# Kernel tuning notes

Hardware: AMD Instinct MI355X
Metric: run time of the kernel (lower is better)

The kernel has to match this reference:

```python
"""Hybrid bidirectional encoder trunk (2 layers) applied to two request groups with shared weights.

Each layer (Hymba-style parallel head groups, Conformer macaron, adaLN conditioning):
  x += 1/2 * g1 * FFN1(mod1(RMSNorm(x)))
  x += g2 * W_out[ norm_A(convmixer) || norm_B(spatial-gating mixer) ] (both from ONE W_in of mod2(RMSNorm(x)))
  x += 1/2 * g3 * FFN2(mod3(RMSNorm(x)))
then one final RMSNorm.
Inputs : x_prompt (BATCH, SEQ, D_MODEL), x_sample (DEC_BATCH, DEC_SEQ, D_MODEL),
         c_prompt (BATCH, D_MODEL), c_sample (DEC_BATCH, D_MODEL), weights.
Outputs: (y_prompt (BATCH, SEQ, D_MODEL), y_sample (DEC_BATCH, DEC_SEQ, D_MODEL)).
"""
import jax, jax.numpy as jnp
from jax import lax

D_MODEL = 1024
BATCH = 8
SEQ = 4096
DEPTH = 2
DEC_BATCH = 2
DEC_SEQ = 16384

HEAD_DIM = 64
N_HEADS_CONV = 8
N_HEADS_SG = 8
D_CONV = N_HEADS_CONV * HEAD_DIM
D_SG = N_HEADS_SG * HEAD_DIM
D_MIX = D_CONV + D_SG
D_IN = 3 * D_CONV + 2 * D_SG
CONV_WIDTH = 3
CHUNK = 128
D_FF = 2816
N_MOD = 9
EPS = 1e-6


def rms_norm(x, g):
    xf = x.astype(jnp.float32)
    y = xf * lax.rsqrt(jnp.mean(xf * xf, axis=-1, keepdims=True) + EPS)
    return (y * g.astype(jnp.float32)).astype(x.dtype)


def layer_norm(x, g):
    xf = x.astype(jnp.float32)
    mu = jnp.mean(xf, axis=-1, keepdims=True)
    d = xf - mu
    y = d * lax.rsqrt(jnp.mean(d * d, axis=-1, keepdims=True) + EPS)
    return (y * g.astype(jnp.float32)).astype(x.dtype)


def swiglu(h, w1, w2):
    gate, up = jnp.split(h @ w1, 2, axis=-1)
    return (jax.nn.silu(gate) * up) @ w2


def centred_depthwise_conv3(h, w):
    hp = jnp.pad(h, ((0, 0), (1, 1), (0, 0)))
    return hp[:, :-2] * w[0] + hp[:, 1:-1] * w[1] + hp[:, 2:] * w[2]


def token_mixing(h, w_in, conv_w, sg_norm_g, sg_ws, sg_bs, grp_norm_g, w_out):
    bsz, seq, _ = h.shape
    z = h @ w_in
    b_gate = z[..., :D_CONV]
    c_gate = z[..., D_CONV:2 * D_CONV]
    x_in = z[..., 2 * D_CONV:3 * D_CONV]
    uv = jax.nn.gelu(z[..., 3 * D_CONV:], approximate=False)
    y_a = b_gate * centred_depthwise_conv3(c_gate * x_in, conv_w)
    u, v = uv[..., :D_SG], uv[..., D_SG:]
    v = layer_norm(v, sg_norm_g)
    vc = v.reshape(bsz, seq // CHUNK, CHUNK, N_HEADS_SG, HEAD_DIM)
    sv = jnp.einsum('hpq,bnqhd->bnphd', sg_ws, vc) + sg_bs.T[None, None, :, :, None]
    y_b = u * sv.reshape(bsz, seq, D_SG)
    y = jnp.concatenate([rms_norm(y_a, grp_norm_g[:D_CONV]),
                         rms_norm(y_b, grp_norm_g[D_CONV:])], axis=-1)
    return y @ w_out


def trunk(x, c, ada_w, ada_b, norm_g, ffn_w1, ffn_w2, mix_w_in, conv_w,
          sg_norm_g, sg_ws, sg_bs, grp_norm_g, mix_w_out, final_g):
    bsz = x.shape[0]
    sc = jax.nn.silu(c)
    for l in range(DEPTH):
        mod = (sc @ ada_w[l] + ada_b[l]).reshape(bsz, N_MOD, 1, D_MODEL)

        def modulate(t, k):
            return rms_norm(t, norm_g[l, k]) * (1 + mod[:, 3 * k + 1]) + mod[:, 3 * k]

        x = x + 0.5 * mod[:, 2] * swiglu(modulate(x, 0), ffn_w1[l, 0], ffn_w2[l, 0])
        x = x + mod[:, 5] * token_mixing(modulate(x, 1), mix_w_in[l], conv_w[l], sg_norm_g[l],
                                         sg_ws[l], sg_bs[l], grp_norm_g[l], mix_w_out[l])
        x = x + 0.5 * mod[:, 8] * swiglu(modulate(x, 2), ffn_w1[l, 1], ffn_w2[l, 1])
    return rms_norm(x, final_g)


def setup_inputs(seed: int = 0) -> dict:
    key = jax.random.key(seed)
    ks = jax.random.split(key, 20)
    f32 = jnp.float32
    nrm = lambda k, s, sc: jax.random.normal(k, s, f32) * sc
    return {
        "x_prompt": nrm(ks[0], (BATCH, SEQ, D_MODEL), 1.0),
        "x_sample": nrm(ks[1], (DEC_BATCH, DEC_SEQ, D_MODEL), 1.0),
        "c_prompt": nrm(ks[2], (BATCH, D_MODEL), 1.0),
        "c_sample": nrm(ks[3], (DEC_BATCH, D_MODEL), 1.0),
        "ada_w": nrm(ks[4], (DEPTH, D_MODEL, N_MOD * D_MODEL), 0.5 * D_MODEL ** -0.5),
        "ada_b": nrm(ks[5], (DEPTH, N_MOD * D_MODEL), 0.01),
        "norm_g": 1.0 + nrm(ks[6], (DEPTH, 3, D_MODEL), 0.02),
        "ffn_w1": nrm(ks[7], (DEPTH, 2, D_MODEL, 2 * D_FF), D_MODEL ** -0.5),
        "ffn_w2": nrm(ks[8], (DEPTH, 2, D_FF, D_MODEL), D_FF ** -0.5),
        "mix_w_in": nrm(ks[9], (DEPTH, D_MODEL, D_IN), D_MODEL ** -0.5),
        "conv_w": nrm(ks[10], (DEPTH, CONV_WIDTH, D_CONV), CONV_WIDTH ** -0.5),
        "sg_norm_g": 1.0 + nrm(ks[11], (DEPTH, D_SG), 0.02),
        "sg_ws": nrm(ks[12], (DEPTH, N_HEADS_SG, CHUNK, CHUNK), CHUNK ** -0.5),
        "sg_bs": 1.0 + nrm(ks[13], (DEPTH, N_HEADS_SG, CHUNK), 0.01),
        "grp_norm_g": 1.0 + nrm(ks[14], (DEPTH, D_MIX), 0.02),
        "mix_w_out": nrm(ks[15], (DEPTH, D_MIX, D_MODEL), D_MIX ** -0.5),
        "final_g": 1.0 + nrm(ks[16], (D_MODEL,), 0.02),
    }


def reference(x_prompt, x_sample, c_prompt, c_sample, ada_w, ada_b, norm_g, ffn_w1, ffn_w2,
              mix_w_in, conv_w, sg_norm_g, sg_ws, sg_bs, grp_norm_g, mix_w_out, final_g):
    y_prompt = trunk(x_prompt, c_prompt, ada_w, ada_b, norm_g, ffn_w1, ffn_w2, mix_w_in, conv_w,
                     sg_norm_g, sg_ws, sg_bs, grp_norm_g, mix_w_out, final_g)
    y_sample = trunk(x_sample, c_sample, ada_w, ada_b, norm_g, ffn_w1, ffn_w2, mix_w_in, conv_w,
                     sg_norm_g, sg_ws, sg_bs, grp_norm_g, mix_w_out, final_g)
    return (y_prompt, y_sample)
```

## Files before the change

### kernel.hip

```cpp
#include <hip/hip_runtime.h>
#include <hip/hip_cooperative_groups.h>
#include <cstdio>
#include <cstdint>
namespace cg = cooperative_groups;

#ifndef MK_PROBE
#define MK_PROBE 0
#endif
#ifndef MK_ONE_LAUNCH
#define MK_ONE_LAUNCH 1
#endif

constexpr int D = 1024, FF = 2816, NUP = 2 * FF, DIN = 2560, ZW = 2048;
constexpr int MTOT = 65536, MP = 32768;
constexpr int NBATCH = 10, NMOD = 9 * D;
constexpr float EPS = 1e-6f;
constexpr int NWAVES = 8, NTHREADS = 512;
constexpr int NPHASES = 25;

constexpr size_t MiB = 1u << 20;
constexpr size_t WS_MOD = 1 * MiB;
constexpr size_t WS_GM = 2 * MiB;
constexpr size_t WS_SV = 3 * MiB;
constexpr size_t WS_RSS = 5 * MiB;
// ... 204 lines not shown
}
struct EpiUp {
    static constexpr bool PERM = true;
    bf16_t* H; const float* rss; const float* S; int rowbase;
    __device__ __forceinline__ void operator()(const f32x4 (&acc)[2][2][4][2], const pg8::Unit& u, int wr, int wc, int fr_, int fq_) const {
        const int lane_ = pg8::lane_id_v(); const int fr = lane_ & 15, fq = lane_ >> 4;
        const int lrow0 = u.pm * 256 + wr * 64 + fr;
        const int b = batch_of(rowbase + u.pm * 256);
        const float* Sb = S + (size_t)b * NUP + u.pn * 256 + wc * 32 + 8 * fq;
        f32x4 sv[2][2];
#pragma unroll
        for (int bj = 0; bj < 2; ++bj)
#pragma unroll
            for (int n = 0; n < 2; ++n) sv[bj][n] = *(const f32x4*)(Sb + bj * 128 + 4 * n);
        float rs8[8]; rows_rstd8(rss, rowbase + lrow0, fq, rs8);
        const int hcol = u.pn * 128 + wc * 32 + 8 * fq;
#pragma unroll
        for (int ai = 0; ai < 2; ++ai)
#pragma unroll
            for (int m = 0; m < 4; ++m) {
                const int lr = lrow0 + ai * 128 + m * 16;
                const float rs = rs8[ai * 4 + m];
                const f32x4 g0 = acc[ai][0][m][0] * rs + sv[0][0], g1 = acc[ai][0][m][1] * rs + sv[0][1];
                const f32x4 u0 = acc[ai][1][m][0] * rs + sv[1][0], u1 = acc[ai][1][m][1] * rs + sv[1][1];
                const f32x2 ha = pg8::silu_mul_pk((f32x2){g0[0], g0[1]}, (f32x2){u0[0], u0[1]}), hb = pg8::silu_mul_pk((f32x2){g0[2], g0[3]}, (f32x2){u0[2], u0[3]});
                const f32x2 hc = pg8::silu_mul_pk((f32x2){g1[0], g1[1]}, (f32x2){u1[0], u1[1]}), hd = pg8::silu_mul_pk((f32x2){g1[2], g1[3]}, (f32x2){u1[2], u1[3]});
                u32x4 w; w.x = cvt_pk_bf16(ha.x, ha.y); w.y = cvt_pk_bf16(hb.x, hb.y); w.z = cvt_pk_bf16(hc.x, hc.y); w.w = cvt_pk_bf16(hd.x, hd.y);
                *(u32x4*)(H + (size_t)lr * FF + hcol) = w;
            }
    }
};

#ifndef RES_DEPTH
#define RES_DEPTH 3
#endif
struct EpiRes {
    static constexpr bool PERM = false;
    const float* xp; const float* xs; int first;
    float* out; bf16_t* xg; float* rss; const float* gate; const float* gm; float coef; int rowbase; int dostore;
    __device__ __forceinline__ void operator()(const f32x4 (&acc)[2][2][4][2], const pg8::Unit& u, int wr, int wc, int fr_, int fq_) const {
        const int lane_ = pg8::lane_id_v(); const int fr = lane_ & 15, fq = lane_ >> 4;
        const int grow0 = rowbase + u.pm * 256 + wr * 64 + fr;
        const int b = batch_of(rowbase + u.pm * 256);
        const int col0 = u.pn * 256 + wc * 32 + 4 * fq;
        const float* rp0 = (first ? (grow0 < MP ? xp + (size_t)grow0 * D : xs + (size_t)(grow0 - MP) * D) : out + (size_t)grow0 * D) + col0;
        f32x4 xi[RES_DEPTH][4];
#pragma unroll
        for (int r = 0; r < RES_DEPTH; ++r)
#pragma unroll
            for (int q = 0; q < 4; ++q) xi[r][q] = *(const f32x4*)(rp0 + (size_t)((r >> 2) * 128 + (r & 3) * 16) * D + (q >> 1) * 128 + (q & 1) * 16);
        const float* gp = gate + (size_t)b * NMOD + col0;
        f32x4 gv[2][2], mv[2][2];
#pragma unroll
        for (int bj = 0; bj < 2; ++bj)
#pragma unroll
            for (int n = 0; n < 2; ++n) { gv[bj][n] = *(const f32x4*)(gp + bj * 128 + n * 16) * coef;
                mv[bj][n] = gm ? *(const f32x4*)(gm + b * D + col0 + bj * 128 + n * 16) : (f32x4){0.f, 0.f, 0.f, 0.f}; }
#pragma unroll
        for (int r = 0; r < 8; ++r) {
            const int ai = r >> 2, m = r & 3;
            const int grow = grow0 + ai * 128 + m * 16;
            f32x4 xo[4];
#pragma unroll
            for (int q = 0; q < 4; ++q) xo[q] = xi[r % RES_DEPTH][q] + gv[q >> 1][q & 1] * acc[ai][q >> 1][m][q & 1];
            if (r + RES_DEPTH < 8) {
                const int r2 = r + RES_DEPTH;
#pragma unroll
                for (int q = 0; q < 4; ++q) xi[r % RES_DEPTH][q] = *(const f32x4*)(rp0 + (size_t)((r2 >> 2) * 128 + (r2 & 3) * 16) * D + (q >> 1) * 128 + (q & 1) * 16);
            }
            float ss = 0.f;
#pragma unroll
            for (int q = 0; q < 4; ++q) {
                const int c = col0 + (q >> 1) * 128 + (q & 1) * 16;
                if (dostore) *(f32x4*)(out + (size_t)grow * D + c) = xo[q];
                ss += (xo[q][0] * xo[q][0] + xo[q][1] * xo[q][1]) + (xo[q][2] * xo[q][2] + xo[q][3] * xo[q][3]);
                if (gm && dostore) { const f32x4 o = xo[q] * mv[q >> 1][q & 1]; u32x2 w; w.x = cvt_pk_bf16(o[0], o[1]); w.y = cvt_pk_bf16(o[2], o[3]); *(u32x2*)(xg + (size_t)grow * D + c) = w; }
            }
            ss += __shfl_xor(ss, 16); ss += __shfl_xor(ss, 32);
            if (fq == 0 && dostore) rss[(size_t)grow * 16 + u.pn * 4 + wc] = ss;
        }
    }
};

struct EpiMixIn {
    static constexpr bool PERM = true;
    bf16_t* Z; const float* rss; const float* S; float* vst;
    __device__ __forceinline__ void operator()(const f32x4 (&acc)[2][2][4][2], const pg8::Unit& u, int wr, int wc, int fr_, int fq_) const {
        const int lane_ = pg8::lane_id_v(); const int fr = lane_ & 15, fq = lane_ >> 4;
        const int row0 = u.pm * 256 + wr * 64 + fr;
        const int b = batch_of(u.pm * 256);
        const float* Sb = S + (size_t)b * DIN + u.pn * 256 + wc * 32 + 8 * fq;
        f32x4 sv[2][2];
#pragma unroll
        for (int bj = 0; bj < 2; ++bj)
#pragma unroll
            for (int n = 0; n < 2; ++n) sv[bj][n] = *(const f32x4*)(Sb + bj * 128 + 4 * n);
        float rs8[8]; rows_rstd8(rss, row0, fq, rs8);
        const int pn = u.pn;
        const int lc = wc * 32 + 8 * fq;
#pragma unroll
        for (int ai = 0; ai < 2; ++ai)
#pragma unroll
            for (int m = 0; m < 4; ++m) {
                const int row = row0 + ai * 128 + m * 16;
                const float rs = rs8[ai * 4 + m];
                f32x4 v00 = acc[ai][0][m][0] * rs + sv[0][0], v01 = acc[ai][0][m][1] * rs + sv[0][1];
                f32x4 v10 = acc[ai][1][m][0] * rs + sv[1][0], v11 = acc[ai][1][m][1] * rs + sv[1][1];
                bf16_t* zr = Z + (size_t)row * ZW;
                if (pn >= 2 && pn < 6) {
                    const f32x4 o0 = v00 * v10, o1 = v01 * v11;
                    u32x4 w; w.x = cvt_pk_bf16(o0[0], o0[1]); w.y = cvt_pk_bf16(o0[2], o0[3]); w.z = cvt_pk_bf16(o1[0], o1[1]); w.w = cvt_pk_bf16(o1[2], o1[3]);
                    *(u32x4*)(zr + 1024 + (pn - 2) * 128 + lc) = w;
                } else {
                    int cbase = pn * 256;
                    if (pn >= 6) {
                        v00 = pg8::gelu4(v00); v01 = pg8::gelu4(v01); v10 = pg8::gelu4(v10); v11 = pg8::gelu4(v11);
                        cbase = pn < 8 ? 512 + (pn - 6) * 256 : 1536 + (pn - 8) * 256;
                    }
                    u32x4 w0, w1;
                    w0.x = cvt_pk_bf16(v00[0], v00[1]); w0.y = cvt_pk_bf16(v00[2], v00[3]); w0.z = cvt_pk_bf16(v01[0], v01[1]); w0.w = cvt_pk_bf16(v01[2], v01[3]);
                    w1.x = cvt_pk_bf16(v10[0], v10[1]); w1.y = cvt_pk_bf16(v10[2], v10[3]); w1.z = cvt_pk_bf16(v11[0], v11[1]); w1.w = cvt_pk_bf16(v11[2], v11[3]);
                    *(u32x4*)(zr + cbase + lc) = w0;
                    *(u32x4*)(zr + cbase + 128 + lc) = w1;
                    if (pn >= 8) {
                        const f32x4 s4 = (v00 + v01) + (v10 + v11);
                        const f32x4 q4 = (v00 * v00 + v01 * v01) + (v10 * v10 + v11 * v11);
                        float s1 = (s4[0] + s4[1]) + (s4[2] + s4[3]), s2 = (q4[0] + q4[1]) + (q4[2] + q4[3]);
                        s1 += __shfl_xor(s1, 16); s1 += __shfl_xor(s1, 32); s2 += __shfl_xor(s2, 16); s2 += __shfl_xor(s2, 32);
                        if (fq == 0) *(f32x2*)(vst + (size_t)row * 16 + ((pn - 8) * 4 + wc) * 2) = (f32x2){s1, s2};
                    }
                }
            }
    }
};

struct Args {
    const float* xp; const float* xs; const float* cp; const float* cs; const float* ada_w; const float* ada_b; const float* norm_g;
    const float* ffn_w1; const float* ffn_w2; const float* mix_w_in; const float* conv_w; const float* sg_norm_g; const float* sg_ws;
    const float* sg_bs; const float* grp_g; const float* mix_w_out; const float* final_g;
    float* out; unsigned char* ws; int ph_lo, ph_hi;
};

__device__ __forceinline__ unsigned f2bf(float f) { unsigned u = __float_as_uint(f); return (u + 0x7fffu + ((u >> 16) & 1u)) >> 16; }
__device__ __forceinline__ unsigned pk2(float lo, float hi) { return f2bf(lo) | (f2bf(hi) << 16); }

__device__ __forceinline__ int map_col(int mode, int s) {
    if (mode == 1) { const int bj = s >= FF ? 1 : 0, h = s - bj * FF; return 256 * (h >> 7) + 128 * bj + (h & 127); }
    if (mode == 2) { if (s >= 512 && s < 1024) { const int q = s - 512; return 512 + 256 * (q >> 7) + (q & 127); }
                     if (s >= 1024 && s < 1536) { const int q = s - 1024; return 512 + 256 * (q >> 7) + 128 + (q & 127); } }
    return s;
}
__device__ __forceinline__ void transpose_item(const float* W, int K, int N, bf16_t* WT, int mode, LAS float* scr, int item, int lane) {
    const int nblk = N / 32, kb = item / nblk, nb = item % nblk, k0 = 64 * kb, n0 = 32 * nb, dn0 = map_col(mode, n0);
#pragma unroll 8
    for (int i = 0; i < 32; ++i) { const int kk = 2 * i + (lane >> 5); scr[kk * 33 + (lane & 31)] = W[(size_t)(k0 + kk) * N + n0 + (lane & 31)]; }
    asm volatile("s_waitcnt lgkmcnt(0)" ::: "memory");
    const int c = lane & 7;
#pragma unroll
    for (int j = 0; j < 4; ++j) { const int n = (lane >> 3) + 8 * j; const LAS float* s = scr + (8 * c) * 33 + n;
        u32x4 o; o.x = pk2(s[0 * 33], s[1 * 33]); o.y = pk2(s[2 * 33], s[3 * 33]); o.z = pk2(s[4 * 33], s[5 * 33]); o.w = pk2(s[6 * 33], s[7 * 33]);
        *(u32x4*)(WT + (size_t)(dn0 + n) * K + k0 + 8 * c) = o; }
    asm volatile("s_waitcnt lgkmcnt(0)" ::: "memory");
}

__device__ __forceinline__ void phase_p0a(const Args& a, LAS unsigned char* lds, int bid, int G, int wave) {
    const int lane = pg8::lane_id_v(), tid = wave * 64 + lane;
    LAS float* sc = (LAS float*)lds;
    LAS float* scr = (LAS float*)(lds + 49152 + wave * 10240);
    float* mod = (float*)(a.ws + WS_MOD);
    if (bid < 288) {
        for (int i = tid; i < NBATCH * D; i += NTHREADS) { const int b = i >> 10, k = i & 1023; const float c = b < 8 ? a.cp[b * D + k] : a.cs[(b - 8) * D + k]; sc[i] = c / (1.0f + __expf(-c)); }
        __syncthreads();
        for (int it = bid; it < 288; it += G) {
            const int l = it / 144, n0 = (it % 144) * 64;
            const float* W = a.ada_w + (size_t)l * D * NMOD + n0 + lane;
            float acc[NBATCH];
#pragma unroll
            for (int b = 0; b < NBATCH; ++b) acc[b] = 0.f;
#pragma unroll 8
            for (int kk = 0; kk < 128; ++kk) { const int k = wave * 128 + kk; const float w = W[(size_t)k * NMOD];
#pragma unroll
                for (int b = 0; b < NBATCH; ++b) acc[b] += sc[b * D + k] * w; }
#pragma unroll
            for (int b = 0; b < NBATCH; ++b) scr[b * 64 + lane] = acc[b];
            __syncthreads();
            for (int i = tid; i < NBATCH * 64; i += NTHREADS) { const int b = i >> 6, c = i & 63; float s = 0.f;
#pragma unroll
                for (int w = 0; w < NWAVES; ++w) s += ((LAS float*)(lds + 49152 + w * 10240))[b * 64 + c];
                mod[((size_t)l * NBATCH + b) * NMOD + n0 + c] = s + a.ada_b[(size_t)l * NMOD + n0 + c]; }
            __syncthreads();
        }
    }
    const int gw = bid * NWAVES + wave, NGW = G * NWAVES;
    constexpr int I_W1 = (D / 64) * (NUP / 32), I_W2 = (FF / 64) * (D / 32), I_WIN = (D / 64) * (DIN / 32), I_WOUT = (D / 64) * (D / 32);
    constexpr int NITEMS = 4 * I_W1 + 4 * I_W2 + 2 * I_WIN + 2 * I_WOUT;
    for (int it = gw; it < NITEMS; it += NGW) {
        int r = it;
        if (r < 4 * I_W1) { const int mi = r / I_W1; transpose_item(a.ffn_w1 + (size_t)mi * D * NUP, D, NUP, (bf16_t*)(a.ws + WS_W1T) + (size_t)mi * NUP * D, 1, scr, r % I_W1, lane); continue; } r -= 4 * I_W1;
        if (r < 4 * I_W2) { const int mi = r / I_W2; transpose_item(a.ffn_w2 + (size_t)mi * FF * D, FF, D, (bf16_t*)(a.ws + WS_W2T) + (size_t)mi * D * FF, 0, scr, r % I_W2, lane); continue; } r -= 4 * I_W2;
        if (r < 2 * I_WIN) { const int mi = r / I_WIN; transpose_item(a.mix_w_in + (size_t)mi * D * DIN, D, DIN, (bf16_t*)(a.ws + WS_WINT) + (size_t)mi * DIN * D, 2, scr, r % I_WIN, lane); continue; } r -= 2 * I_WIN;
        { const int mi = r / I_WOUT; transpose_item(a.mix_w_out + (size_t)mi * D * D, D, D, (bf16_t*)(a.ws + WS_WOUTT) + (size_t)mi * D * D, 0, scr, r % I_WOUT, lane); }
    }
    { const f32x4* src = (const f32x4*)a.sg_ws; u32x2* dst = (u32x2*)(a.ws + WS_WSG);
      for (int i = bid * NTHREADS + tid; i < 2 * 8 * 128 * 128 / 4; i += G * NTHREADS) { const f32x4 v = src[i]; u32x2 w; w.x = pk2(v[0], v[1]); w.y = pk2(v[2], v[3]); dst[i] = w; } }
}

__device__ __forceinline__ void phase_p0b(const Args& a, LAS unsigned char* lds, int bid, int G, int wave) {
    const int lane = pg8::lane_id_v(), tid = wave * 64 + lane;
    const float* mod = (const float*)(a.ws + WS_MOD);
    float* gmt = (float*)(a.ws + WS_GM);
    for (int i = bid * NTHREADS + tid; i < 6 * NBATCH * D; i += G * NTHREADS) {
        const int d = i & 1023, b = (i >> 10) % NBATCH, lk = i / (NBATCH * D), l = lk / 3, k = lk % 3;
        gmt[i] = a.norm_g[(l * 3 + k) * D + d] * (1.0f + mod[((size_t)l * NBATCH + b) * NMOD + (3 * k + 1) * D + d]);
    }
    const int gw = bid * NWAVES + wave, NGW = G * NWAVES;
    LAS float* sh = (LAS float*)lds;
    for (int lk = 0; lk < 6; ++lk) {
        const int l = lk / 3, k = lk % 3;
        const int Nk = (k == 1) ? DIN : NUP;
        const bf16_t* WT = (k == 1) ? (const bf16_t*)(a.ws + WS_WINT) + (size_t)l * DIN * D : (const bf16_t*)(a.ws + WS_W1T) + (size_t)(l * 2 + (k == 2 ? 1 : 0)) * NUP * D;
        float* Sout = (float*)(a.ws + WS_SV) + (size_t)l * SV_LAYER + (k == 0 ? 0 : (k == 1 ? NBATCH * NUP : NBATCH * (NUP + DIN)));
        __syncthreads();
        for (int i = tid; i < NBATCH * D; i += NTHREADS) { const int b = i >> 10, d = i & 1023; sh[i] = mod[((size_t)l * NBATCH + b) * NMOD + (3 * k) * D + d]; }
        __syncthreads();
        for (int p = gw; p < Nk; p += NGW) {
            const u32x4 w0 = *(const u32x4*)(WT + (size_t)p * D + 8 * lane), w1 = *(const u32x4*)(WT + (size_t)p * D + 512 + 8 * lane);
            float wf[16];
#pragma unroll
            for (int j = 0; j < 4; ++j) { wf[2 * j] = bf_lo(w0[j]); wf[2 * j + 1] = bf_hi(w0[j]); wf[8 + 2 * j] = bf_lo(w1[j]); wf[8 + 2 * j + 1] = bf_hi(w1[j]); }
            float res = 0.f;
#pragma unroll
            for (int b = 0; b < NBATCH; ++b) {
                const LAS f32x4* s0 = (const LAS f32x4*)(sh + b * D + 8 * lane); const LAS f32x4* s1 = (const LAS f32x4*)(sh + b * D + 512 + 8 * lane);
                const f32x4 a0 = s0[0], a1 = s0[1], a2 = s1[0], a3 = s1[1];
                float s = 0.f;
#pragma unroll
                for (int j = 0; j < 4; ++j) s += a0[j] * wf[j] + a1[j] * wf[4 + j] + a2[j] * wf[8 + j] + a3[j] * wf[12 + j];
                s = wave_sum(s);
                if (lane == b) res = s;
            }
            if (lane < NBATCH) Sout[(size_t)lane * Nk + p] = res;
        }
    }
    const float* gm0 = nullptr; (void)gm0;
    bf16_t* xg = (bf16_t*)(a.ws + WS_XG); float* rss = (float*)(a.ws + WS_RSS);
    for (int r = gw; r < MTOT; r += NGW) {
        const int b = batch_of(r);
        const float* xr = r < MP ? a.xp + (size_t)r * D : a.xs + (size_t)(r - MP) * D;
        float ss = 0.f; f32x4 v[4];
#pragma unroll
        for (int j = 0; j < 4; ++j) { v[j] = *(const f32x4*)(xr + 4 * lane + 256 * j); ss += (v[j][0] * v[j][0] + v[j][1] * v[j][1]) + (v[j][2] * v[j][2] + v[j][3] * v[j][3]); }
        ss = wave_sum(ss);
        if (lane < 16) rss[(size_t)r * 16 + lane] = lane == 0 ? ss : 0.f;
#pragma unroll
        for (int j = 0; j < 4; ++j) { const int d = 4 * lane + 256 * j;
            const f32x4 g = *(const f32x4*)(a.norm_g + d); const f32x4 sc = *(const f32x4*)(mod + (size_t)b * NMOD + D + d);
            const f32x4 o = v[j] * (g * (sc + 1.0f));
            u32x2 w; w.x = cvt_pk_bf16(o[0], o[1]); w.y = cvt_pk_bf16(o[2], o[3]); *(u32x2*)(xg + (size_t)r * D + d) = w; }
    }
}

__device__ __forceinline__ void phase_final(const Args& a, int bid, int G, int wave) {
    const int lane = pg8::lane_id_v();
    const int gw = bid * NWAVES + wave, NGW = G * NWAVES;
    const float* rss = (const float*)(a.ws + WS_RSS);
    f32x4 fg[4];
#pragma unroll
    for (int j = 0; j < 4; ++j) fg[j] = *(const f32x4*)(a.final_g + 4 * lane + 256 * j);
    for (int r = gw; r < MTOT; r += NGW) {
        float s = rss[(size_t)r * 16 + (lane & 15)];
        s += __shfl_xor(s, 1); s += __shfl_xor(s, 2); s += __shfl_xor(s, 4); s += __shfl_xor(s, 8);
        const float rs = rsqrtf(s * (1.0f / D) + EPS);
        float* xr = a.out + (size_t)r * D;
#pragma unroll
        for (int j = 0; j < 4; ++j) { f32x4 v = *(const f32x4*)(xr + 4 * lane + 256 * j); v = v * rs * fg[j]; *(f32x4*)(xr + 4 * lane + 256 * j) = v; }
    }
}

__device__ __forceinline__ bool seq_start(int t) { return t < MP ? (t & 4095) == 0 : (t & 16383) == 0; }
__device__ __forceinline__ void unpack8(const u32x4 w, float (&f)[8]) {
#pragma unroll
    for (int j = 0; j < 4; ++j) { f[2 * j] = bf_lo(w[j]); f[2 * j + 1] = bf_hi(w[j]); }
}
constexpr int VT_LD = 136;
__device__ __forceinline__ void phase_mixer(const Args& a, LAS unsigned char* lds, int l, int bid, int G, int dostore, int wave) {
    const int lane = pg8::lane_id_v(), tid = wave * 64 + lane, fr = lane & 15, fq = lane >> 4;
    bf16_t* Z = (bf16_t*)(a.ws + WS_ZH);
    const float* vst = (const float*)(a.ws + WS_VST);
    const float* convw = a.conv_w + (size_t)l * 3 * 512;
    const float* sgn = a.sg_norm_g + (size_t)l * 512;
    const bf16_t* wsg = (const bf16_t*)(a.ws + WS_WSG) + (size_t)l * 8 * 128 * 128;
    const float* sgb = a.sg_bs + (size_t)l * 8 * 128;
    const float* gg = a.grp_g + (size_t)l * 1024;
    LAS f32x2* st = (LAS f32x2*)lds;
    LAS bf16_t* vT = (LAS bf16_t*)(lds + 1024);
    for (int ch = bid; ch < MTOT / 128; ch += G) {
        const int r0 = ch * 128;
        if (tid < 128) {
            const f32x4* p = (const f32x4*)(vst + (size_t)(r0 + tid) * 16); float s1 = 0.f, s2 = 0.f;
#pragma unroll
            for (int i = 0; i < 4; ++i) { const f32x4 v = p[i]; s1 += v[0] + v[2]; s2 += v[1] + v[3]; }
            const float mean = s1 * (1.0f / 512.0f); const float var = fmaxf(s2 * (1.0f / 512.0f) - mean * mean, 0.f);
            st[tid] = (f32x2){mean, rsqrtf(var + EPS)};
        }
        {
            const int t0 = r0 + 16 * wave, c0 = 8 * lane;
            float w0[8], w1[8], w2[8], g8[8];
#pragma unroll
            for (int j = 0; j < 8; ++j) { w0[j] = convw[c0 + j]; w1[j] = convw[512 + c0 + j]; w2[j] = convw[1024 + c0 + j]; g8[j] = gg[c0 + j]; }
            float prev[8], cur[8], nxt[8];
            { u32x4 w = (u32x4){0u, 0u, 0u, 0u}; if (!seq_start(t0)) w = *(const u32x4*)(Z + (size_t)(t0 - 1) * ZW + 1024 + c0); unpack8(w, prev); }
            { const u32x4 w = *(const u32x4*)(Z + (size_t)t0 * ZW + 1024 + c0); unpack8(w, cur); }
#pragma unroll 4
            for (int i = 0; i < 16; ++i) {
                const int t = t0 + i;
                { u32x4 w = (u32x4){0u, 0u, 0u, 0u}; if (!(t + 1 >= MTOT || seq_start(t + 1))) w = *(const u32x4*)(Z + (size_t)(t + 1) * ZW + 1024 + c0); unpack8(w, nxt); }
                float bg[8]; { const u32x4 w = *(const u32x4*)(Z + (size_t)t * ZW + c0); unpack8(w, bg); }
                float y[8]; float ss = 0.f;
#pragma unroll
                for (int j = 0; j < 8; ++j) { y[j] = bg[j] * (w0[j] * prev[j] + w1[j] * cur[j] + w2[j] * nxt[j]); ss += y[j] * y[j]; }
                ss = wave_sum(ss);
                const float rs = rsqrtf(ss * (1.0f / 512.0f) + EPS);
                u32x4 o;
                o.x = cvt_pk_bf16(y[0] * rs * g8[0], y[1] * rs * g8[1]); o.y = cvt_pk_bf16(y[2] * rs * g8[2], y[3] * rs * g8[3]);
                o.z = cvt_pk_bf16(y[4] * rs * g8[4], y[5] * rs * g8[5]); o.w = cvt_pk_bf16(y[6] * rs * g8[6], y[7] * rs * g8[7]);
                if (dostore) *(u32x4*)(Z + (size_t)t * ZW + c0) = o;
#pragma unroll
                for (int j = 0; j < 8; ++j) { prev[j] = cur[j]; cur[j] = nxt[j]; }
            }
        }
        __syncthreads();
        f32x4 acc[8][4];
        float ss = 0.f;
        const int prow = 16 * wave + fr;
#pragma unroll
        for (int h = 0; h < 8; ++h) {
            LAS bf16_t* vb = vT + (h & 1) * 64 * VT_LD;
#pragma unroll
            for (int i = 0; i < 2; ++i) {
                const int q = (tid >> 3) + 64 * i, dc = tid & 7;
                const u32x4 w = *(const u32x4*)(Z + (size_t)(r0 + q) * ZW + 1536 + h * 64 + dc * 8);
                float f[8]; unpack8(w, f);
                const f32x2 ms = st[q];
                const f32x4 ga = *(const f32x4*)(sgn + h * 64 + dc * 8), gb = *(const f32x4*)(sgn + h * 64 + dc * 8 + 4);
#pragma unroll
                for (int j = 0; j < 8; ++j) { const float gj = j < 4 ? ga[j] : gb[j - 4]; const float vn = (f[j] - ms.x) * ms.y * gj; vb[(dc * 8 + j) * VT_LD + q] = (bf16_t)f2bf(vn); }
            }
            bf16x8 wf[4];
#pragma unroll
            for (int ks = 0; ks < 4; ++ks) wf[ks] = *(const bf16x8*)(wsg + ((size_t)(h * 128 + prow)) * 128 + fq * 8 + 32 * ks);
            __syncthreads();
#pragma unroll
            for (int nd = 0; nd < 4; ++nd) {
                f32x4 c = (f32x4){0.f, 0.f, 0.f, 0.f};
#pragma unroll
                for (int ks = 0; ks < 4; ++ks) {
                    const bf16x8 vf = *(const LAS bf16x8*)(vb + (16 * nd + fr) * VT_LD + fq * 8 + 32 * ks);
                    c = __builtin_amdgcn_mfma_f32_16x16x32_bf16(vf, wf[ks], c, 0, 0, 0);
                }
                const float bias = sgb[h * 128 + prow];
                const u32x2 uw = *(const u32x2*)(Z + (size_t)(r0 + prow) * ZW + 512 + h * 64 + 16 * nd + 4 * fq);
                f32x4 y; y[0] = bf_lo(uw.x) * (c[0] + bias); y[1] = bf_hi(uw.x) * (c[1] + bias); y[2] = bf_lo(uw.y) * (c[2] + bias); y[3] = bf_hi(uw.y) * (c[3] + bias);
                ss += (y[0] * y[0] + y[1] * y[1]) + (y[2] * y[2] + y[3] * y[3]);
                acc[h][nd] = y;
            }
        }
        ss += __shfl_xor(ss, 16); ss += __shfl_xor(ss, 32);
        const float rs = rsqrtf(ss * (1.0f / 512.0f) + EPS);
#pragma unroll
        for (int h = 0; h < 8; ++h)
#pragma unroll
            for (int nd = 0; nd < 4; ++nd) {
                const int c = h * 64 + 16 * nd + 4 * fq;
                const f32x4 g = *(const f32x4*)(gg + 512 + c);
                const f32x4 o = acc[h][nd] * rs * g;
                u32x2 w; w.x = cvt_pk_bf16(o[0], o[1]); w.y = cvt_pk_bf16(o[2], o[3]);
                if (dostore) *(u32x2*)(Z + (size_t)(r0 + prow) * ZW + 512 + c) = w;
            }
        __syncthreads();
    }
}


#define XB_TMO      128
#define XB_XCNT(j)  (256  + 64 * (j))
#define XB_XSUB(j)  (1280 + 64 * (j))
#define XB_XGEN(j)  (2304 + 64 * (j))
#define XB_TOP      3328
#define XB_TOPGEN   3392
#define XCD_BAR_WORDS 3456
#define XB_SPIN_CAP (1u << 20)
__device__ __forceinline__ unsigned xb_ld(unsigned* p)              { return __hip_atomic_load(p, __ATOMIC_RELAXED, __HIP_MEMORY_SCOPE_AGENT); }
__device__ __forceinline__ unsigned xb_add(unsigned* p, unsigned v) { return __hip_atomic_fetch_add(p, v, __ATOMIC_RELAXED, __HIP_MEMORY_SCOPE_AGENT); }
__device__ __forceinline__ unsigned xb_xcc_id() { return (unsigned)__builtin_amdgcn_s_getreg((3 << 11) | 20) & 0xFu; }
#define XB_SPIN(cond, bar) do { unsigned _sp = 0; while (cond) { __builtin_amdgcn_s_sleep(1); \
    if ((++_sp & 255u) == 0u) { if (xb_ld(&(bar)[XB_TMO])) break; if (_sp > XB_SPIN_CAP) { atomicAdd(&(bar)[XB_TMO], 1u); break; } } } } while (0)
struct XcdBarrier { unsigned* bar; unsigned x; volatile LAS unsigned* st; };
__device__ __forceinline__ XcdBarrier xcd_barrier_post(unsigned* bar, volatile LAS unsigned* st, int wave) {
    XcdBarrier b; b.bar = bar; b.x = xb_xcc_id(); b.st = st;
    if (wave == 0 && pg8::lane_id_v() == 0) (void)xb_add(&bar[XB_XCNT(b.x)], 1u);
    return b;
}
__device__ __forceinline__ void xcd_barrier_complete(unsigned* bar, unsigned x, unsigned& nloc, unsigned& nx) {
    const unsigned G = gridDim.x * gridDim.y * gridDim.z;
    unsigned sum, cnt, mine, sp = 0u;
    for (;;) {
        sum = 0u; cnt = 0u; mine = 0u;
#pragma unroll
        for (unsigned j = 0; j < 16; ++j) { const unsigned c = xb_ld(&bar[XB_XCNT(j)]); sum += c; cnt += (c > 0u) ? 1u : 0u; mine = (j == x) ? c : mine; }
        if (sum == G) break;
        __builtin_amdgcn_s_sleep(1);
        if ((++sp & 255u) == 0u) { if (xb_ld(&bar[XB_TMO])) break; if (sp > XB_SPIN_CAP) { atomicAdd(&bar[XB_TMO], 1u); break; } }
    }
    nloc = mine > 0u ? mine : 1u; nx = cnt > 0u ? cnt : 1u;
}
__device__ __forceinline__ void xcd_barrier(const XcdBarrier& b, int wave) {
    asm volatile("s_waitcnt vmcnt(0)" ::: "memory");
    __syncthreads();
    if (wave == 0 && pg8::lane_id_v() == 0) {
        unsigned* bar = b.bar;
        __builtin_amdgcn_s_waitcnt(0);
        unsigned nloc = b.st[0], nx = b.st[1];
        if (nloc == 0u) { xcd_barrier_complete(bar, b.x, nloc, nx); b.st[0] = nloc; b.st[1] = nx; }
        const unsigned old = xb_add(&bar[XB_XSUB(b.x)], 1u);
        const unsigned gen = old / nloc;
        if (old + 1u == (gen + 1u) * nloc) {
            __builtin_amdgcn_fence(__ATOMIC_RELEASE, "agent");
            asm volatile("s_waitcnt vmcnt(0)" ::: "memory");
            const unsigned og = xb_add(&bar[XB_TOP], 1u);
            const unsigned tg = og / nx;
            if (og + 1u == (tg + 1u) * nx) xb_add(&bar[XB_TOPGEN], 1u);
            else XB_SPIN(xb_ld(&bar[XB_TOPGEN]) == tg, bar);
            __builtin_amdgcn_fence(__ATOMIC_ACQUIRE, "agent");
            xb_add(&bar[XB_XGEN(b.x)], 1u);
            asm volatile("s_waitcnt vmcnt(0)" ::: "memory");
        } else {
            XB_SPIN(xb_ld(&bar[XB_XGEN(b.x)]) == gen, bar);
            __builtin_amdgcn_fence(__ATOMIC_ACQUIRE, "agent");
            asm volatile("s_waitcnt vmcnt(0)" ::: "memory");
        }
    }
    __syncthreads();
}

__global__ void __launch_bounds__(NTHREADS, 2) fwd_megakernel(Args a) {
    extern __shared__ __attribute__((aligned(16))) unsigned char lds_raw[];
    LAS unsigned char* lds = (LAS unsigned char*)lds_raw;
    const int G = gridDim.x, bid = blockIdx.x;
    unsigned char* ws = a.ws;
    volatile LAS unsigned* bst = (volatile LAS unsigned*)(lds + 131072 + 512);
    if (threadIdx.x < 2) bst[threadIdx.x] = 0u;
    __syncthreads();
    XcdBarrier xbar; xbar.bar = (unsigned*)ws; xbar.x = 0; xbar.st = bst;
    const int wave = __builtin_amdgcn_readfirstlane(threadIdx.x >> 6);
    if (a.ph_hi - a.ph_lo > 1) xbar = xcd_barrier_post((unsigned*)ws, bst, wave);
    int ph0 = a.ph_lo;
    if (ph0 == 0 && a.ph_hi > 1) { phase_p0a(a, lds, bid, G, wave); cg::this_grid().sync(); ph0 = 1; }
#define GRID_SYNC(first) do { xcd_barrier(xbar, wave); } while (0)
    for (int ph = ph0; ph < a.ph_hi; ++ph) {
        int nrep = 1;
#if MK_PROBE == 1
        if (ph <= 1) nrep = 2;
#elif MK_PROBE == 2
        if (ph >= 2 && ph < NPHASES - 1) { const int s_ = (ph - 2) % 11; if (s_ == 0 || s_ == 2 || s_ == 7 || s_ == 9) nrep = 2; }
#elif MK_PROBE == 5
        if (ph >= 2 && ph < NPHASES - 1) { const int s_ = (ph - 2) % 11; if (s_ == 5) nrep = 2; }
#elif MK_PROBE == 6
        if (ph >= 2 && ph < NPHASES - 1) { const int s_ = (ph - 2) % 11; if (s_ == 1 || s_ == 3 || s_ == 6 || s_ == 8 || s_ == 10) nrep = 2; }
#elif MK_PROBE == 4
        if (ph >= 2 && ph < NPHASES - 1) { const int s_ = (ph - 2) % 11; if (s_ == 4) nrep = 2; }
#endif
        asm volatile("" : "+s"(nrep));
        for (int rep = 0; rep < nrep; ++rep) {
        int dostore = (rep + 1 == nrep) ? 1 : 0; dostore = __builtin_amdgcn_readfirstlane(dostore);
        if (ph == 0) phase_p0a(a, lds, bid, G, wave);
        else if (ph == 1) phase_p0b(a, lds, bid, G, wave);
        else if (ph == NPHASES - 1) phase_final(a, bid, G, wave);
        else {
            const int q = ph - 2, l = q / 11, s = q % 11;
            const float* mod_l = (const float*)(ws + WS_MOD) + (size_t)l * NBATCH * NMOD;
            const float* gmt = (const float*)(ws + WS_GM);
            const float* svl = (const float*)(ws + WS_SV) + (size_t)l * SV_LAYER;
            float* rss = (float*)(ws + WS_RSS);
            bf16_t* xg = (bf16_t*)(ws + WS_XG);
            bf16_t* zh = (bf16_t*)(ws + WS_ZH);
            if (s == 5) phase_mixer(a, lds, l, bid, G, dostore, wave);
            else if (s == 4) {
                pg8::Gemm g{xg, (const bf16_t*)(ws + WS_WINT) + (size_t)l * DIN * D, MTOT, DIN, D, D};
                pg8::StaticOrder S; S.init(MTOT, DIN, G, bid);
                EpiMixIn E{zh, rss, svl + NBATCH * NUP, (float*)(ws + WS_VST)};
                pg8::gemm_phase<EpiMixIn, pg8::StaticOrder, true, true>(lds, g, S, E, wave);
            } else if (s == 6) {
                pg8::Gemm g{zh, (const bf16_t*)(ws + WS_WOUTT) + (size_t)l * D * D, MTOT, D, D, ZW};
                pg8::StaticOrder S; S.init(MTOT, D, G, bid);
                EpiRes E{a.xp, a.xs, 0, a.out, xg, rss, mod_l + 5 * D, gmt + (size_t)(l * 3 + 2) * NBATCH * D, 1.0f, 0, dostore};
                pg8::gemm_phase<EpiRes, pg8::StaticOrder, true, true>(lds, g, S, E, wave);
            } else {
                const int f = s >= 7 ? 1 : 0, s2 = f ? s - 7 : s, half = s2 >> 1, rowbase = half * MP;
                if ((s2 & 1) == 0) {
                    pg8::Gemm g{xg + (size_t)rowbase * D, (const bf16_t*)(ws + WS_W1T) + (size_t)(l * 2 + f) * NUP * D, MP, NUP, D, D};
                    pg8::StaticOrder S; S.init(MP, NUP, G, bid);
                    EpiUp E{zh, rss, svl + (f ? NBATCH * (NUP + DIN) : 0), rowbase};
                    pg8::gemm_phase<EpiUp, pg8::StaticOrder, true, true>(lds, g, S, E, wave);
                } else {
                    pg8::Gemm g{zh, (const bf16_t*)(ws + WS_W2T) + (size_t)(l * 2 + f) * D * FF, MP, D, FF, FF};
                    pg8::StaticOrder S; S.init(MP, D, G, bid);
                    const float* gmn = f == 0 ? gmt + (size_t)(l * 3 + 1) * NBATCH * D : (l == 0 ? gmt + (size_t)3 * NBATCH * D : nullptr);
                    EpiRes E{a.xp, a.xs, (l == 0 && f == 0) ? 1 : 0, a.out, xg, rss, mod_l + (f ? 8 : 2) * D, gmn, 0.5f, rowbase, dostore};
                    pg8::gemm_phase<EpiRes, pg8::StaticOrder, true, true>(lds, g, S, E, wave);
                }
            }
        }
        if (rep + 1 < nrep) GRID_SYNC(0);
        }
        if (ph + 1 < a.ph_hi) GRID_SYNC(ph == a.ph_lo);
// ... 41 lines not shown
```

Measured before the change: 6.381 ms.

## Batch transposes, MFMA-ize adaLN matvec, prefetch and swizzle spatial-gating loads

The p0b modulation matvec is rewritten to use 16x16x32 bf16 MFMA over 16-row weight tiles, with the work split across all waves globally instead of one per-layer loop that stages activations in LDS behind block barriers. The transpose helper now issues all global loads into registers before writing to LDS, and some loops get larger unroll factors. In the spatial-gating mixer, the next head's V rows and weights are prefetched into registers, the u-operand loads are hoisted, and an XOR swizzle is added to the transposed V LDS layout to avoid bank conflicts. The matvec now rounds its activation inputs to bf16, and the extra prefetch registers may reduce occupancy.

```diff
diff --git a/kernel.hip b/kernel.hip
--- a/kernel.hip
+++ b/kernel.hip
@@ -380,8 +380,11 @@
 }
 __device__ __forceinline__ void transpose_item(const float* W, int K, int N, bf16_t* WT, int mode, LAS float* scr, int item, int lane) {
     const int nblk = N / 32, kb = item / nblk, nb = item % nblk, k0 = 64 * kb, n0 = 32 * nb, dn0 = map_col(mode, n0);
-#pragma unroll 8
-    for (int i = 0; i < 32; ++i) { const int kk = 2 * i + (lane >> 5); scr[kk * 33 + (lane & 31)] = W[(size_t)(k0 + kk) * N + n0 + (lane & 31)]; }
+    float tv[32];
+#pragma unroll
+    for (int i = 0; i < 32; ++i) { const int kk = 2 * i + (lane >> 5); tv[i] = W[(size_t)(k0 + kk) * N + n0 + (lane & 31)]; }
+#pragma unroll
+    for (int i = 0; i < 32; ++i) { const int kk = 2 * i + (lane >> 5); scr[kk * 33 + (lane & 31)] = tv[i]; }
     asm volatile("s_waitcnt lgkmcnt(0)" ::: "memory");
     const int c = lane & 7;
 #pragma unroll
@@ -405,7 +408,7 @@
             float acc[NBATCH];
 #pragma unroll
             for (int b = 0; b < NBATCH; ++b) acc[b] = 0.f;
-#pragma unroll 8
+#pragma unroll 16
             for (int kk = 0; kk < 128; ++kk) { const int k = wave * 128 + kk; const float w = W[(size_t)k * NMOD];
 #pragma unroll
                 for (int b = 0; b < NBATCH; ++b) acc[b] += sc[b * D + k] * w; }
@@ -442,36 +445,29 @@
         gmt[i] = a.norm_g[(l * 3 + k) * D + d] * (1.0f + mod[((size_t)l * NBATCH + b) * NMOD + (3 * k + 1) * D + d]);
     }
     const int gw = bid * NWAVES + wave, NGW = G * NWAVES;
-    LAS float* sh = (LAS float*)lds;
-    for (int lk = 0; lk < 6; ++lk) {
-        const int l = lk / 3, k = lk % 3;
+    for (int t = gw; t < 2 * 864; t += NGW) {
+        const int l = t / 864, r = t % 864;
+        int k, tile; if (r < 352) { k = 0; tile = r; } else if (r < 512) { k = 1; tile = r - 352; } else { k = 2; tile = r - 512; }
         const int Nk = (k == 1) ? DIN : NUP;
         const bf16_t* WT = (k == 1) ? (const bf16_t*)(a.ws + WS_WINT) + (size_t)l * DIN * D : (const bf16_t*)(a.ws + WS_W1T) + (size_t)(l * 2 + (k == 2 ? 1 : 0)) * NUP * D;
         float* Sout = (float*)(a.ws + WS_SV) + (size_t)l * SV_LAYER + (k == 0 ? 0 : (k == 1 ? NBATCH * NUP : NBATCH * (NUP + DIN)));
-        __syncthreads();
-        for (int i = tid; i < NBATCH * D; i += NTHREADS) { const int b = i >> 10, d = i & 1023; sh[i] = mod[((size_t)l * NBATCH + b) * NMOD + (3 * k) * D + d]; }
-        __syncthreads();
-        for (int p = gw; p < Nk; p += NGW) {
-            const u32x4 w0 = *(const u32x4*)(WT + (size_t)p * D + 8 * lane), w1 = *(const u32x4*)(WT + (size_t)p * D + 512 + 8 * lane);
-            float wf[16];
-#pragma unroll
-            for (int j = 0; j < 4; ++j) { wf[2 * j] = bf_lo(w0[j]); wf[2 * j + 1] = bf_hi(w0[j]); wf[8 + 2 * j] = bf_lo(w1[j]); wf[8 + 2 * j + 1] = bf_hi(w1[j]); }
-            float res = 0.f;
-#pragma unroll
-            for (int b = 0; b < NBATCH; ++b) {
-                const LAS f32x4* s0 = (const LAS f32x4*)(sh + b * D + 8 * lane); const LAS f32x4* s1 = (const LAS f32x4*)(sh + b * D + 512 + 8 * lane);
-                const f32x4 a0 = s0[0], a1 = s0[1], a2 = s1[0], a3 = s1[1];
-                float s = 0.f;
-#pragma unroll
-                for (int j = 0; j < 4; ++j) s += a0[j] * wf[j] + a1[j] * wf[4 + j] + a2[j] * wf[8 + j] + a3[j] * wf[12 + j];
-                s = wave_sum(s);
-                if (lane == b) res = s;
-            }
-            if (lane < NBATCH) Sout[(size_t)lane * Nk + p] = res;
-        }
+        const int p0 = tile * 16, ii = lane & 15, kq = lane >> 4;
+        const bf16_t* xrow = WT + (size_t)(p0 + ii) * D + kq * 8;
+        const float* yrow = mod + ((size_t)l * NBATCH + (ii < NBATCH ? ii : 0)) * NMOD + (3 * k) * D + kq * 8;
+        const float ymask = ii < NBATCH ? 1.0f : 0.0f;
+        f32x4 sacc = (f32x4){0.f, 0.f, 0.f, 0.f};
+#pragma unroll 8
+        for (int ks = 0; ks < 32; ++ks) {
+            const bf16x8 xf = *(const bf16x8*)(xrow + ks * 32);
+            const f32x4 y0 = *(const f32x4*)(yrow + ks * 32) * ymask, y1 = *(const f32x4*)(yrow + ks * 32 + 4) * ymask;
+            u32x4 yp; yp.x = cvt_pk_bf16(y0[0], y0[1]); yp.y = cvt_pk_bf16(y0[2], y0[3]); yp.z = cvt_pk_bf16(y1[0], y1[1]); yp.w = cvt_pk_bf16(y1[2], y1[3]);
+            sacc = __builtin_amdgcn_mfma_f32_16x16x32_bf16(xf, __builtin_bit_cast(bf16x8, yp), sacc, 0, 0, 0);
+        }
+        if (ii < NBATCH) *(f32x4*)(Sout + (size_t)ii * Nk + p0 + 4 * kq) = sacc;
     }
     const float* gm0 = nullptr; (void)gm0;
     bf16_t* xg = (bf16_t*)(a.ws + WS_XG); float* rss = (float*)(a.ws + WS_RSS);
+#pragma unroll 2
     for (int r = gw; r < MTOT; r += NGW) {
         const int b = batch_of(r);
         const float* xr = r < MP ? a.xp + (size_t)r * D : a.xs + (size_t)(r - MP) * D;
@@ -561,34 +557,49 @@
         f32x4 acc[8][4];
         float ss = 0.f;
         const int prow = 16 * wave + fr;
+        const int sq = tid >> 3, sdc = tid & 7;
+        u32x4 vw[2]; bf16x8 wf[4];
+#pragma unroll
+        for (int i = 0; i < 2; ++i) vw[i] = *(const u32x4*)(Z + (size_t)(r0 + sq + 64 * i) * ZW + 1536 + sdc * 8);
+#pragma unroll
+        for (int ks = 0; ks < 4; ++ks) wf[ks] = *(const bf16x8*)(wsg + ((size_t)prow) * 128 + fq * 8 + 32 * ks);
 #pragma unroll
         for (int h = 0; h < 8; ++h) {
             LAS bf16_t* vb = vT + (h & 1) * 64 * VT_LD;
+            const f32x4 ga = *(const f32x4*)(sgn + h * 64 + sdc * 8), gb = *(const f32x4*)(sgn + h * 64 + sdc * 8 + 4);
 #pragma unroll
             for (int i = 0; i < 2; ++i) {
-                const int q = (tid >> 3) + 64 * i, dc = tid & 7;
-                const u32x4 w = *(const u32x4*)(Z + (size_t)(r0 + q) * ZW + 1536 + h * 64 + dc * 8);
-                float f[8]; unpack8(w, f);
+                const int q = sq + 64 * i;
+                float f[8]; unpack8(vw[i], f);
                 const f32x2 ms = st[q];
-                const f32x4 ga = *(const f32x4*)(sgn + h * 64 + dc * 8), gb = *(const f32x4*)(sgn + h * 64 + dc * 8 + 4);
-#pragma unroll
-                for (int j = 0; j < 8; ++j) { const float gj = j < 4 ? ga[j] : gb[j - 4]; const float vn = (f[j] - ms.x) * ms.y * gj; vb[(dc * 8 + j) * VT_LD + q] = (bf16_t)f2bf(vn); }
-            }
-            bf16x8 wf[4];
-#pragma unroll
-            for (int ks = 0; ks < 4; ++ks) wf[ks] = *(const bf16x8*)(wsg + ((size_t)(h * 128 + prow)) * 128 + fq * 8 + 32 * ks);
+                const int qs = (((q >> 3) ^ sdc) << 3) | (q & 7);
+#pragma unroll
+                for (int j = 0; j < 8; ++j) { const float gj = j < 4 ? ga[j] : gb[j - 4]; const float vn = (f[j] - ms.x) * ms.y * gj; vb[(sdc * 8 + j) * VT_LD + qs] = (bf16_t)f2bf(vn); }
+            }
+            bf16x8 wcur[4];
+#pragma unroll
+            for (int ks = 0; ks < 4; ++ks) wcur[ks] = wf[ks];
+            u32x2 uw[4];
+#pragma unroll
+            for (int nd = 0; nd < 4; ++nd) uw[nd] = *(const u32x2*)(Z + (size_t)(r0 + prow) * ZW + 512 + h * 64 + 16 * nd + 4 * fq);
+            const float bias = sgb[h * 128 + prow];
+            if (h + 1 < 8) {
+#pragma unroll
+                for (int i = 0; i < 2; ++i) vw[i] = *(const u32x4*)(Z + (size_t)(r0 + sq + 64 * i) * ZW + 1536 + (h + 1) * 64 + sdc * 8);
+#pragma unroll
+                for (int ks = 0; ks < 4; ++ks) wf[ks] = *(const bf16x8*)(wsg + ((size_t)((h + 1) * 128 + prow)) * 128 + fq * 8 + 32 * ks);
+            }
             __syncthreads();
 #pragma unroll
             for (int nd = 0; nd < 4; ++nd) {
                 f32x4 c = (f32x4){0.f, 0.f, 0.f, 0.f};
+                const int rowv = 16 * nd + fr, sw = (rowv >> 3) & 7;
 #pragma unroll
                 for (int ks = 0; ks < 4; ++ks) {
-                    const bf16x8 vf = *(const LAS bf16x8*)(vb + (16 * nd + fr) * VT_LD + fq * 8 + 32 * ks);
-                    c = __builtin_amdgcn_mfma_f32_16x16x32_bf16(vf, wf[ks], c, 0, 0, 0);
+                    const bf16x8 vf = *(const LAS bf16x8*)(vb + rowv * VT_LD + (((fq + 4 * ks) ^ sw) << 3));
+                    c = __builtin_amdgcn_mfma_f32_16x16x32_bf16(vf, wcur[ks], c, 0, 0, 0);
                 }
-                const float bias = sgb[h * 128 + prow];
-                const u32x2 uw = *(const u32x2*)(Z + (size_t)(r0 + prow) * ZW + 512 + h * 64 + 16 * nd + 4 * fq);
-                f32x4 y; y[0] = bf_lo(uw.x) * (c[0] + bias); y[1] = bf_hi(uw.x) * (c[1] + bias); y[2] = bf_lo(uw.y) * (c[2] + bias); y[3] = bf_hi(uw.y) * (c[3] + bias);
+                f32x4 y; y[0] = bf_lo(uw[nd].x) * (c[0] + bias); y[1] = bf_hi(uw[nd].x) * (c[1] + bias); y[2] = bf_lo(uw[nd].y) * (c[2] + bias); y[3] = bf_hi(uw[nd].y) * (c[3] + bias);
                 ss += (y[0] * y[0] + y[1] * y[1]) + (y[2] * y[2] + y[3] * y[3]);
                 acc[h][nd] = y;
             }
```

Result: no change. 6.284 ms (-1.5%).
